# Optimization experiments

Measured on AMD Instinct MI355X. Metric: run time of the kernel, lower is better.

The kernel has to match this reference:

```python
import math
import jax, jax.numpy as jnp
from jax import lax

D_MODEL = 1024
BATCH = 16
SEQ = 2048
DEPTH = 4

GRID_W = 64
CTX_LEN = 256
HEAD_DIM = 64
ROPE_BASE = 10000.0
EPS = 1e-6
Q_BLOCK = 128
N_MOD = 6
D_FF = 4 * D_MODEL
N_EVEN = (DEPTH + 1) // 2
N_ODD = DEPTH // 2

GQA_Q_HEADS = 12
GQA_KV_HEADS = 4
GQA_GROUP = GQA_Q_HEADS // GQA_KV_HEADS
GQA_Q_W = GQA_Q_HEADS * HEAD_DIM
GQA_KV_W = GQA_KV_HEADS * HEAD_DIM
SSM_WIDTH = 256
SSM_GROUP = 16
SSM_GROUPS = SSM_WIDTH // SSM_GROUP
SSM_STATE = 64
SSM_DT_MIN = 0.001
SSM_DT_MAX = 0.1
EVEN_IN_W = GQA_Q_W + 2 * GQA_KV_W + SSM_WIDTH
EVEN_MIX_W = GQA_Q_W + SSM_WIDTH

MLA_HEADS = 8
MLA_Q_RANK = 512
MLA_KV_RANK = 256
MLA_NOPE = 64
MLA_ROPE = 32
MLA_QK = MLA_NOPE + MLA_ROPE
MLA_V = 64
NA_HEADS = 8
NA_W = NA_HEADS * HEAD_DIM
NA_WIN_R = 8
NA_WIN_C = 16
ODD_IN_W = MLA_Q_RANK + MLA_KV_RANK + MLA_ROPE + 3 * NA_W
ODD_MIX_W = MLA_HEADS * MLA_V + NA_W


def rms_norm(x, g):
    xf = x.astype(jnp.float32)
    y = xf * lax.rsqrt(jnp.mean(jnp.square(xf), axis=-1, keepdims=True) + EPS)
    return (y * g.astype(jnp.float32)).astype(x.dtype)


def modulate(x, g, shift, scale):
    return rms_norm(x, g) * (1 + scale) + shift


def axial_rope_tables(n_tokens, rot_dim):
    t = jnp.arange(n_tokens)
    rows = (t // GRID_W).astype(jnp.float32)
    cols = (t % GRID_W).astype(jnp.float32)
    axis_dim = rot_dim // 2
    freqs = ROPE_BASE ** (-jnp.arange(0, axis_dim, 2, dtype=jnp.float32) / axis_dim)
    ang_r = rows[:, None] * freqs
    ang_c = cols[:, None] * freqs
    ang = jnp.concatenate([ang_r, ang_r, ang_c, ang_c], axis=-1)
    return jnp.cos(ang), jnp.sin(ang)


def apply_axial_rope(x, cos, sin):
    xf = x.astype(jnp.float32)
    x1, x2, x3, x4 = jnp.split(xf, 4, axis=-1)
    rot = jnp.concatenate([-x2, x1, -x4, x3], axis=-1)
    return (xf * cos[:, None, :] + rot * sin[:, None, :]).astype(x.dtype)


def blocked_attention(q, k, v, scale):
    b, n = q.shape[:2]
    nb = n // Q_BLOCK
    qb = jnp.swapaxes(q.reshape((b, nb, Q_BLOCK) + q.shape[2:]), 0, 1)

    def one_block(qblk):
        s = jnp.einsum('bqkgd,bskd->bkgqs', qblk, k, preferred_element_type=jnp.float32) * scale
        p = jax.nn.softmax(s, axis=-1).astype(v.dtype)
        return jnp.einsum('bkgqs,bskd->bqkgd', p, v)

    out = lax.map(one_block, qb)
    return jnp.swapaxes(out, 0, 1).reshape((b, n) + out.shape[3:])


def s5_discretize(lam_re, lam_im, log_dt, b_re, b_im):
    f32 = jnp.float32
    lam_re, lam_im = lam_re.astype(f32), lam_im.astype(f32)
    dt = jnp.exp(log_dt.astype(f32))[:, None]
    mag = jnp.exp(lam_re * dt)
    a_re = mag * jnp.cos(lam_im * dt)
    a_im = mag * jnp.sin(lam_im * dt)
    den = jnp.square(lam_re) + jnp.square(lam_im)
    f_re = ((a_re - 1.0) * lam_re + a_im * lam_im) / den
    f_im = (a_im * lam_re - (a_re - 1.0) * lam_im) / den
    b_re, b_im = b_re.astype(f32), b_im.astype(f32)
    bb_re = f_re[..., None] * b_re - f_im[..., None] * b_im
    bb_im = f_re[..., None] * b_im + f_im[..., None] * b_re
    return a_re, a_im, bb_re, bb_im


def _complex_affine_combine(e1, e2):
    a1r, a1i, b1r, b1i = e1
    a2r, a2i, b2r, b2i = e2
    return (a2r * a1r - a2i * a1i, a2r * a1i + a2i * a1r,
            a2r * b1r - a2i * b1i + b2r, a2r * b1i + a2i * b1r + b2i)


def s5_scan(u, a_re, a_im, bb_re, bb_im, h0=None):
    n = u.shape[1]
    bu_re = jnp.einsum('bngp,gsp->bngs', u, bb_re)
    bu_im = jnp.einsum('bngp,gsp->bngs', u, bb_im)
    shape = (1, n) + a_re.shape
    ar = jnp.broadcast_to(a_re, shape)
    ai = jnp.broadcast_to(a_im, shape)
    p_re, p_im, h_re, h_im = lax.associative_scan(_complex_affine_combine, (ar, ai, bu_re, bu_im), axis=1)
    if h0 is not None:
        h0_re, h0_im = h0[0][:, None], h0[1][:, None]
        h_re = h_re + p_re * h0_re - p_im * h0_im
        h_im = h_im + p_re * h0_im + p_im * h0_re
    return h_re, h_im


def s5_readout(h_re, h_im, c_re, c_im):
    return jnp.einsum('bngs,gps->bngp', h_re, c_re) - jnp.einsum('bngs,gps->bngp', h_im, c_im)


def maybe_flip(t, d):
    return t[:, ::-1] if d == 1 else t


def s5_mixer(u_lat, u_ctx, lam_re, lam_im, log_dt, b_re, b_im, c_re, c_im, d_skip, w_glu, b_glu, need_ctx):
    f32 = jnp.float32
    out_dtype = u_lat.dtype

    def grouped(u):
        return u.astype(f32).reshape(u.shape[:2] + (SSM_GROUPS, SSM_GROUP))

    ul, uc = grouped(u_lat), grouped(u_ctx)
    d_g = d_skip.astype(f32).reshape(SSM_GROUPS, SSM_GROUP)
    y_lat = d_g * ul
    y_ctx = d_g * uc if need_ctx else None
    for d in range(2):
        a_re, a_im, bb_re, bb_im = s5_discretize(lam_re[d], lam_im[d], log_dt[d], b_re[d], b_im[d])
        cr, ci = c_re[d].astype(f32), c_im[d].astype(f32)
        hc_re, hc_im = s5_scan(maybe_flip(uc, d), a_re, a_im, bb_re, bb_im)
        hl_re, hl_im = s5_scan(maybe_flip(ul, d), a_re, a_im, bb_re, bb_im, h0=(hc_re[:, -1], hc_im[:, -1]))
        y_lat = y_lat + maybe_flip(s5_readout(hl_re, hl_im, cr, ci), d)
        if need_ctx:
            y_ctx = y_ctx + maybe_flip(s5_readout(hc_re, hc_im, cr, ci), d)
    wg, bg = w_glu.astype(f32), b_glu.astype(f32)

    def glu(y):
        y = jax.nn.gelu(y.reshape(y.shape[:2] + (SSM_WIDTH,)))
        return (y * jax.nn.sigmoid(y @ wg + bg)).astype(out_dtype)

    return glu(y_lat), (glu(y_ctx) if need_ctx else None)


def even_mixer(h_lat, h_ctx, w_in, w_out, g_q, g_k, lam_re, lam_im, log_dt, b_re, b_im, c_re, c_im,
               d_skip, w_glu, b_glu, need_ctx):
    b, n, _ = h_lat.shape
    n_ctx = h_ctx.shape[1]
    cos, sin = axial_rope_tables(n, HEAD_DIM)
    cuts = [GQA_Q_W, GQA_Q_W + GQA_KV_W, GQA_Q_W + 2 * GQA_KV_W]

    def project(h):
        t = h.shape[:2]
        q, k, v, u = jnp.split(h @ w_in, cuts, axis=-1)
        q = rms_norm(q.reshape(t + (GQA_Q_HEADS, HEAD_DIM)), g_q)
        k = rms_norm(k.reshape(t + (GQA_KV_HEADS, HEAD_DIM)), g_k)
        v = v.reshape(t + (GQA_KV_HEADS, HEAD_DIM))
        return q, k, v, u

    def grouped_q(q):
        return q.reshape(q.shape[:2] + (GQA_KV_HEADS, GQA_GROUP, HEAD_DIM))

    q_l, k_l, v_l, u_l = project(h_lat)
    q_c, k_c, v_c, u_c = project(h_ctx)
    q_l = apply_axial_rope(q_l, cos, sin)
    k_l = apply_axial_rope(k_l, cos, sin)
    scale = HEAD_DIM ** -0.5
    att_l = blocked_attention(grouped_q(q_l), jnp.concatenate([k_c, k_l], axis=1),
                              jnp.concatenate([v_c, v_l], axis=1), scale).reshape(b, n, GQA_Q_W)
    ssm_l, ssm_c = s5_mixer(u_l, u_c, lam_re, lam_im, log_dt, b_re, b_im, c_re, c_im, d_skip, w_glu, b_glu, need_ctx)
    out_l = jnp.concatenate([att_l, ssm_l], axis=-1) @ w_out
    out_c = None
    if need_ctx:
        att_c = blocked_attention(grouped_q(q_c), k_c, v_c, scale).reshape(b, n_ctx, GQA_Q_W)
        out_c = jnp.concatenate([att_c, ssm_c], axis=-1) @ w_out
    return out_l, out_c


def neighbourhood_attention(q, k, v, k_ctx, v_ctx, rpb, rows):
    b, n, h, dh = q.shape
    wr = min(NA_WIN_R, rows)
    n_loc = wr * NA_WIN_C
    scale = dh ** -0.5
    kg = k.reshape(b, rows, GRID_W, h, dh)
    vg = v.reshape(b, rows, GRID_W, h, dh)
    qg = jnp.swapaxes(q.reshape(b, rows, GRID_W, h, dh), 0, 1)
    row_start = jnp.clip(jnp.arange(rows) - wr // 2, 0, rows - wr)
    q_col = jnp.arange(GRID_W)
    col_idx = jnp.clip(q_col - NA_WIN_C // 2, 0, GRID_W - NA_WIN_C)[:, None] + jnp.arange(NA_WIN_C)
    col_bias = rpb[:, :, col_idx - q_col[:, None] + (NA_WIN_C - 1)]

    def one_row(args):
        r, q_row = args
        rs = row_start[r]
        kw = lax.dynamic_slice_in_dim(kg, rs, wr, axis=1)[:, :, col_idx]
        vw = lax.dynamic_slice_in_dim(vg, rs, wr, axis=1)[:, :, col_idx]
        bias = jnp.transpose(col_bias[:, rs + jnp.arange(wr) - r + (NA_WIN_R - 1)], (0, 2, 1, 3))
        s_loc = jnp.einsum('bqhd,bjqchd->bhqjc', q_row, kw, preferred_element_type=jnp.float32) * scale + bias
        s_ctx = jnp.einsum('bqhd,bshd->bhqs', q_row, k_ctx, preferred_element_type=jnp.float32) * scale
        s = jnp.concatenate([s_loc.reshape(b, h, GRID_W, n_loc), s_ctx], axis=-1)
        p = jax.nn.softmax(s, axis=-1).astype(v.dtype)
        p_loc = p[..., :n_loc].reshape(b, h, GRID_W, wr, NA_WIN_C)
        return (jnp.einsum('bhqjc,bjqchd->bqhd', p_loc, vw)
                + jnp.einsum('bhqs,bshd->bqhd', p[..., n_loc:], v_ctx))

    out = lax.map(one_row, (jnp.arange(rows), qg))
    return jnp.swapaxes(out, 0, 1).reshape(b, n, h * dh)


def odd_mixer(h_lat, h_ctx, w_in, w_out, g_cq, g_ckv, w_uq, w_ukv, g_mq, g_mk, g_nq, g_nk, rpb, need_ctx):
    b, n, _ = h_lat.shape
    n_ctx = h_ctx.shape[1]
    rows = n // GRID_W
    cos, sin = axial_rope_tables(n, MLA_ROPE)
    c1 = MLA_Q_RANK
    c2 = c1 + MLA_KV_RANK
    c3 = c2 + MLA_ROPE
    cuts = [c1, c2, c3, c3 + NA_W, c3 + 2 * NA_W]

    def project(h):
        t = h.shape[:2]
        cq, ckv, kr, nq, nk, nv = jnp.split(h @ w_in, cuts, axis=-1)
        q = (rms_norm(cq, g_cq) @ w_uq).reshape(t + (MLA_HEADS, MLA_QK))
        kv = (rms_norm(ckv, g_ckv) @ w_ukv).reshape(t + (MLA_HEADS, MLA_NOPE + MLA_V))
        k = jnp.concatenate([kv[..., :MLA_NOPE],
                             jnp.broadcast_to(kr[:, :, None, :], t + (MLA_HEADS, MLA_ROPE))], axis=-1)
        mla = (rms_norm(q, g_mq), rms_norm(k, g_mk), kv[..., MLA_NOPE:])
        na = (rms_norm(nq.reshape(t + (NA_HEADS, HEAD_DIM)), g_nq),
              rms_norm(nk.reshape(t + (NA_HEADS, HEAD_DIM)), g_nk),
              nv.reshape(t + (NA_HEADS, HEAD_DIM)))
        return mla, na

    def rope_tail(t):
# ... rest of the reference not shown
```

## Files before the change

kernel.hip:

```cpp
#include <hip/hip_runtime.h>
#include <hip/hip_cooperative_groups.h>
#include <cstdio>
namespace cg = cooperative_groups;

typedef unsigned short u16;
using bf16x8 = __attribute__((ext_vector_type(8))) short;
using f32x16 = __attribute__((ext_vector_type(16))) float;
using f32x4 = __attribute__((ext_vector_type(4))) float;
typedef __attribute__((ext_vector_type(2))) __bf16 bf2_t;
using u32x4 = __attribute__((ext_vector_type(4))) unsigned;
#define DI __device__ __forceinline__
#define MFMA32(a, b, c) __builtin_amdgcn_mfma_f32_32x32x16_bf16((a), (b), (c), 0, 0, 0)
#define MFMA16(a, b, c) __builtin_amdgcn_mfma_f32_16x16x32_bf16((a), (b), (c), 0, 0, 0)

#ifndef DUP_MASK
#define DUP_MASK 0
#endif
#define DUPN(bit) (((DUP_MASK) >> (bit)) & 1 ? 2 : 1)
constexpr int NTHR = 256;
constexpr int NLAT = 32768, NTOK = 36864, SP = 2304;
constexpr float EPSF = 1e-6f;
constexpr float LOG2E = 1.4426950408889634f;
constexpr int SMEM_BYTES = 73728;
constexpr int CP = 132;

constexpr size_t SZ_EIN = 1536ull * 1024 * 2, SZ_SQ = 1024ull * 1024 * 2, SZ_OIN = 2432ull * 1024 * 2;
constexpr size_t SZ_UQ = 1024ull * 512 * 2, SZ_UKV = 1024ull * 256 * 2, SZ_GLU = 256ull * 256 * 2;
constexpr size_t OFF_EIN = 0;
constexpr size_t OFF_EOUT = OFF_EIN + 2 * SZ_EIN;
constexpr size_t OFF_OIN = OFF_EOUT + 2 * SZ_SQ;
constexpr size_t OFF_OOUT = OFF_OIN + 2 * SZ_OIN;
constexpr size_t OFF_UQ = OFF_OOUT + 2 * SZ_SQ;
constexpr size_t OFF_UKV = OFF_UQ + 2 * SZ_UQ;
constexpr size_t OFF_GLU = OFF_UKV + 2 * SZ_UKV;
constexpr size_t OFF_FF1 = OFF_GLU + 2 * SZ_GLU;
constexpr size_t OFF_FF2 = OFF_FF1 + 4096ull * 1024 * 2;
constexpr size_t OFF_MODV = OFF_FF2 + 4096ull * 1024 * 2;
constexpr size_t OFF_ROPE = OFF_MODV + 4ull * 17 * 6144 * 4;
constexpr size_t OFF_SA = OFF_ROPE + 16384;
constexpr size_t OFF_SAL = OFF_SA + 4096 * 8;
constexpr size_t OFF_SBB = OFF_SAL + 4096 * 8;
constexpr size_t OFF_XC = OFF_SBB + 4096ull * 32 * 4;
constexpr size_t OFF_ABUF = OFF_XC + 4096ull * 1024 * 4;
constexpr size_t OFF_R1 = OFF_ABUF + (size_t)NTOK * 1024 * 2;
constexpr size_t E_Q = OFF_R1;
constexpr size_t E_K = E_Q + 16ull * 12 * SP * 64 * 2;
constexpr size_t E_VT = E_K + 16ull * 4 * SP * 64 * 2;
constexpr size_t E_U = E_VT + 16ull * 4 * SP * 64 * 2;
constexpr size_t E_E = E_U + (size_t)NTOK * 256 * 4;
constexpr size_t E_YG = E_E + 16ull * 16 * 2 * 36 * 64 * 8;
constexpr size_t O_CQ = OFF_R1;
constexpr size_t O_CKV = O_CQ + (size_t)NTOK * 512 * 2;
constexpr size_t O_KR = O_CKV + (size_t)NTOK * 256 * 2;
constexpr size_t O_PS = O_KR + (size_t)NTOK * 32 * 4;
constexpr size_t O_NQ = O_PS + (size_t)NTOK * 8 * 4;
constexpr size_t O_NK = O_NQ + 16ull * 8 * SP * 64 * 2;
constexpr size_t O_NVT = O_NK + 16ull * 8 * SP * 64 * 2;
constexpr size_t O_MQ = O_NVT + 16ull * 8 * SP * 64 * 2;
constexpr size_t O_MK = O_MQ + 16ull * 8 * SP * 96 * 2;
constexpr size_t O_MVT = O_MK + 16ull * 8 * SP * 96 * 2;
constexpr size_t O_END = O_MVT + 16ull * 8 * SP * 64 * 2;
constexpr size_t OFF_H = OFF_R1;

struct P {
  const float *x, *c, *ctx, *c_ctx, *w_mod, *b_mod, *g_norm1, *g_norm2, *w_ff1, *w_ff2;
  const float *e_w_in, *e_w_out, *e_g_q, *e_g_k, *lam_re, *lam_im, *log_dt, *b_re, *b_im, *c_re, *c_im, *ssm_d, *w_glu, *b_glu;
  const float *o_w_in, *o_w_out, *g_cq, *g_ckv, *w_uq, *w_ukv, *g_mq, *g_mk, *g_nq, *g_nk, *rpb;
  float* out;
  char* ws;
};

DI unsigned pack2(float a, float b) { bf2_t v; v[0] = (__bf16)a; v[1] = (__bf16)b; return __builtin_bit_cast(unsigned, v); }
DI u16 f2bf(float a) { __bf16 v = (__bf16)a; return __builtin_bit_cast(u16, v); }
DI float bf2f(u16 v) { return __uint_as_float(((unsigned)v) << 16); }
DI int otid() { int t = threadIdx.x; asm volatile("" : "+v"(t)); return t; }
DI int tok_row(int b, int pos) { return pos < 256 ? NLAT + b * 256 + pos : b * 2048 + pos - 256; }

DI int map_col(int mapk, int n, int N) {
  if (mapk == 0) return n < N ? n : -1;
  if (mapk == 1) { if (n < 768) return n; if (n < 2304) return n + 32; if (n < 2336) return n - 2304 + 768; return -1; }
  int h = n >> 7, jj = n & 127; return jj < 96 ? h * 96 + jj : -1;
}
DI void tr_tile(const float* __restrict__ src, int K, int N, int Npad, int mapk, const float* __restrict__ ks,
                        u16* __restrict__ dst, int tile, char* smem) {
  float* tl = (float*)smem;
  const int tid = otid();
  const int tnn = Npad >> 6;
  const int n0 = (tile % tnn) * 64, k0 = (tile / tnn) * 64;
  const int nn = tid & 63;
  const int sn = map_col(mapk, n0 + nn, N);
#pragma unroll 4
  for (int i = 0; i < 16; ++i) {
    int kk = (tid >> 6) + 4 * i;
    float v = 0.f;
    if (sn >= 0) { v = src[(size_t)(k0 + kk) * N + sn]; if (ks) v *= ks[k0 + kk]; }
    tl[kk * 65 + nn] = v;
  }
  __syncthreads();
#pragma unroll 4
  for (int i = 0; i < 16; ++i) {
    int n2 = (tid >> 6) + 4 * i, kk = tid & 63;
    dst[(size_t)(n0 + n2) * K + k0 + kk] = f2bf(tl[kk * 65 + n2]);
  }
  __syncthreads();
}

DI void ff_convert(const P& p, int layer, char* smem) {
  u16* f1 = (u16*)(p.ws + OFF_FF1);
  u16* f2 = (u16*)(p.ws + OFF_FF2);
  const float* s1 = p.w_ff1 + (size_t)layer * 1024 * 4096;
  const float* s2 = p.w_ff2 + (size_t)layer * 4096 * 1024;
  for (int t = gridDim.x - 1 - blockIdx.x; t < 2048; t += gridDim.x) {
    if (t < 1024) tr_tile(s1, 1024, 4096, 4096, 0, nullptr, f1, t, smem);
    else tr_tile(s2, 4096, 1024, 1024, 0, nullptr, f2, t - 1024, smem);
  }
}

DI void prologue(const P& p, char* smem) {
  const int tid = otid();
  float* modv = (float*)(p.ws + OFF_MODV);
  for (int it = blockIdx.x; it < 384; it += gridDim.x) {
    float* cond = (float*)smem;
    for (int idx = tid; idx < 17 * 1024; idx += NTHR) {
      int bb = idx >> 10, k = idx & 1023;
      float v = bb < 16 ? p.c[bb * 1024 + k] : p.c_ctx[k];
      cond[idx] = v / (1.f + __expf(-v));
    }
    __syncthreads();
    const int l = it / 96, n = (it % 96) * 64 + (tid & 63), kq = tid >> 6;
    float acc[17];
#pragma unroll
    for (int i = 0; i < 17; ++i) acc[i] = 0.f;
    const float* wp = p.w_mod + ((size_t)l * 1024 + kq * 256) * 6144 + n;
    for (int k4 = 0; k4 < 64; ++k4) {
      float w0 = wp[(size_t)(k4 * 4 + 0) * 6144], w1 = wp[(size_t)(k4 * 4 + 1) * 6144];
      float w2 = wp[(size_t)(k4 * 4 + 2) * 6144], w3 = wp[(size_t)(k4 * 4 + 3) * 6144];
#pragma unroll
      for (int bb = 0; bb < 17; ++bb) {
        float4 c4 = *(const float4*)(cond + bb * 1024 + kq * 256 + k4 * 4);
        acc[bb] += c4.x * w0 + c4.y * w1 + c4.z * w2 + c4.w * w3;
      }
    }
    __syncthreads();
    float* red = (float*)smem;
#pragma unroll
    for (int bb = 0; bb < 17; ++bb) red[(kq * 17 + bb) * 64 + (tid & 63)] = acc[bb];
    __syncthreads();
    for (int o = tid; o < 17 * 64; o += NTHR) {
      int bb = o >> 6, nn = o & 63;
      int ncol = (it % 96) * 64 + nn;
      float s = red[(0 * 17 + bb) * 64 + nn] + red[(1 * 17 + bb) * 64 + nn] + red[(2 * 17 + bb) * 64 + nn] + red[(3 * 17 + bb) * 64 + nn];
      modv[((size_t)l * 17 + bb) * 6144 + ncol] = s + p.b_mod[l * 6144 + ncol];
    }
    __syncthreads();
  }
  {
    float* rt = (float*)(p.ws + OFF_ROPE);
    for (int idx = blockIdx.x * NTHR + tid; idx < 1024 + 512; idx += gridDim.x * NTHR) {
      if (idx < 1024) {
        int pos = idx >> 4, i = idx & 15;
        float f = powf(10000.f, -(float)(2 * i) / 32.f);
        float a = (float)pos * f;
        rt[idx] = cosf(a); rt[1024 + idx] = sinf(a);
      } else {
        int q = idx - 1024; int pos = q >> 3, i = q & 7;
        float f = powf(10000.f, -(float)(2 * i) / 16.f);
        float a = (float)pos * f;
        rt[2048 + q] = cosf(a); rt[2560 + q] = sinf(a);
      }
    }
    float2* SA = (float2*)(p.ws + OFF_SA);
    float2* SAL = (float2*)(p.ws + OFF_SAL);
    float* SBB = (float*)(p.ws + OFF_SBB);
    for (int idx = blockIdx.x * NTHR + tid; idx < 4096; idx += gridDim.x * NTHR) {
      float lre = p.lam_re[idx], lim = p.lam_im[idx];
      float dt = expf(p.log_dt[idx >> 6]);
      float mag = expf(lre * dt);
      float are = mag * cosf(lim * dt), aim = mag * sinf(lim * dt);
      float den = lre * lre + lim * lim;
      float fre = ((are - 1.f) * lre + aim * lim) / den;
      float fim = (aim * lre - (are - 1.f) * lim) / den;
      SA[idx] = make_float2(are, aim);
      float pr = are, pi = aim;
#pragma unroll
      for (int q = 0; q < 6; ++q) { float nr = pr * pr - pi * pi, ni = 2.f * pr * pi; pr = nr; pi = ni; }
      SAL[idx] = make_float2(pr, pi);
#pragma unroll
      for (int q = 0; q < 16; ++q) {
        float br = p.b_re[(size_t)idx * 16 + q], bi = p.b_im[(size_t)idx * 16 + q];
        SBB[(size_t)idx * 32 + q] = fre * br - fim * bi;
        SBB[(size_t)idx * 32 + 16 + q] = fre * bi + fim * br;
      }
    }
  }
  for (int t = gridDim.x - 1 - blockIdx.x; t < 3424; t += gridDim.x) {
    int j = t / 1712, r = t % 1712;
    if (r < 384) tr_tile(p.e_w_in + (size_t)j * 1024 * 1536, 1024, 1536, 1536, 0, nullptr, (u16*)(p.ws + OFF_EIN + j * SZ_EIN), r, smem);
    else if (r < 640) tr_tile(p.e_w_out + (size_t)j * 1024 * 1024, 1024, 1024, 1024, 0, nullptr, (u16*)(p.ws + OFF_EOUT + j * SZ_SQ), r - 384, smem);
    else if (r < 1248) tr_tile(p.o_w_in + (size_t)j * 1024 * 2336, 1024, 2336, 2432, 1, nullptr, (u16*)(p.ws + OFF_OIN + j * SZ_OIN), r - 640, smem);
    else if (r < 1504) tr_tile(p.o_w_out + (size_t)j * 1024 * 1024, 1024, 1024, 1024, 0, nullptr, (u16*)(p.ws + OFF_OOUT + j * SZ_SQ), r - 1248, smem);
    else if (r < 1632) tr_tile(p.w_uq + (size_t)j * 512 * 768, 512, 768, 1024, 2, p.g_cq + j * 512, (u16*)(p.ws + OFF_UQ + j * SZ_UQ), r - 1504, smem);
    else if (r < 1696) tr_tile(p.w_ukv + (size_t)j * 256 * 1024, 256, 1024, 1024, 0, p.g_ckv + j * 256, (u16*)(p.ws + OFF_UKV + j * SZ_UKV), r - 1632, smem);
    else tr_tile(p.w_glu + (size_t)j * 256 * 256, 256, 256, 256, 0, nullptr, (u16*)(p.ws + OFF_GLU + j * SZ_GLU), r - 1696, smem);
  }
}

DI void norm_phase(const float* __restrict__ xl, const float* __restrict__ xc, const float* __restrict__ g,
                           const float* __restrict__ modl, int shift_i, int scale_i, int nrows, u16* __restrict__ dst) {
  const int tid_ = otid();
  const int lane = tid_ & 63;
  const int gw = blockIdx.x * 4 + (tid_ >> 6);
  for (int R = gw; R < nrows; R += gridDim.x * 4) {
    const float* src = R < NLAT ? xl + (size_t)R * 1024 : xc + (size_t)(R - NLAT) * 1024;
    const int mrow = R < NLAT ? (R >> 11) : 16;
    float4 v[4];
    float ss = 0.f;
#pragma unroll
    for (int i = 0; i < 4; ++i) {
      v[i] = *(const float4*)(src + lane * 4 + 256 * i);
      ss += v[i].x * v[i].x + v[i].y * v[i].y + v[i].z * v[i].z + v[i].w * v[i].w;
    }
#pragma unroll
    for (int o = 32; o >= 1; o >>= 1) ss += __shfl_xor(ss, o);
    const float rstd = rsqrtf(ss * (1.f / 1024.f) + EPSF);
    const float* sh = modl + (size_t)mrow * 6144 + shift_i * 1024;
    const float* sc = modl + (size_t)mrow * 6144 + scale_i * 1024;
#pragma unroll
    for (int i = 0; i < 4; ++i) {
      int col = lane * 4 + 256 * i;
      float4 gg = *(const float4*)(g + col), s4 = *(const float4*)(sh + col), c4 = *(const float4*)(sc + col);
      float y0 = v[i].x * rstd * gg.x * (1.f + c4.x) + s4.x;
      float y1 = v[i].y * rstd * gg.y * (1.f + c4.y) + s4.y;
      float y2 = v[i].z * rstd * gg.z * (1.f + c4.z) + s4.z;
      float y3 = v[i].w * rstd * gg.w * (1.f + c4.w) + s4.w;
      uint2 o2; o2.x = pack2(y0, y1); o2.y = pack2(y2, y3);
      *(uint2*)(dst + (size_t)R * 1024 + col) = o2;
    }
  }
}

enum { EPI_EVEN_IN = 0, EPI_ODD_IN, EPI_UQ, EPI_UKV, EPI_GLU, EPI_RESID, EPI_RELU2 };

struct EpiArgs {
  int j;
  const float* gate;
  const float* src_lat; const float* src_ctx; float* dst_lat; float* dst_ctx;
};

DI void store16(u16* dst, const float* y) {
  uint4 a, b;
  a.x = pack2(y[0], y[1]); a.y = pack2(y[2], y[3]); a.z = pack2(y[4], y[5]); a.w = pack2(y[6], y[7]);
  b.x = pack2(y[8], y[9]); b.y = pack2(y[10], y[11]); b.z = pack2(y[12], y[13]); b.w = pack2(y[14], y[15]);
  *(uint4*)dst = a; *(uint4*)(dst + 8) = b;
}
DI void load16(const float* s, float* v) {
#pragma unroll
  for (int q = 0; q < 4; ++q) { float4 t = *(const float4*)(s + 4 * q); v[4 * q] = t.x; v[4 * q + 1] = t.y; v[4 * q + 2] = t.z; v[4 * q + 3] = t.w; }
}

DI void epi_head64(const P& p, const float* Cs, int b, int pos0, bool isctx, const float* __restrict__ g, bool rope,
                   u16* __restrict__ dstbase, int H, int head0) {
  const int tid = otid(), sub = tid & 7, hh = sub >> 2, jq = sub & 3;
  const float* rt = (const float*)(p.ws + OFF_ROPE);
#pragma unroll 1
  for (int pass = 0; pass < 4; ++pass) {
    const int row = pass * 32 + (tid >> 3);
    float v[16], pv[16];
    load16(Cs + row * CP + 16 * sub, v);
    float ss = 0.f;
#pragma unroll
    for (int i = 0; i < 16; ++i) ss += v[i] * v[i];
    ss += __shfl_xor(ss, 1); ss += __shfl_xor(ss, 2);
    const float rs = rsqrtf(ss * (1.f / 64.f) + EPSF);
#pragma unroll
    for (int i = 0; i < 16; ++i) v[i] = v[i] * rs * g[16 * jq + i];
    const int pos = pos0 + row;
    if (rope && !isctx) {
      load16(Cs + row * CP + 16 * (sub ^ 1), pv);
      const int lp = pos - 256;
      const int ti = (jq < 2) ? (lp >> 6) : (lp & 63);
      const float sgn = (jq & 1) ? 1.f : -1.f;
#pragma unroll
      for (int i = 0; i < 16; ++i) {
        float pn = pv[i] * rs * g[16 * (jq ^ 1) + i];
        float cs = rt[ti * 16 + i], sn = rt[1024 + ti * 16 + i];
        v[i] = v[i] * cs + sgn * pn * sn;
      }
    }
    store16(dstbase + (((size_t)b * H + head0 + hh) * SP + pos) * 64 + 16 * jq, v);
  }
}

DI void epi_vt(const float* Cs, int b, int pos0, u16* __restrict__ dstbase, int H, int head0, int c0, int ncols, float mul_unused) {
  const int tid = otid();
  const int cl = tid % ncols, tg = tid / ncols, ngrp = NTHR / ncols;
  const int col = c0 + cl;
  const int head = head0 + (cl >> 6), d = cl & 63;
  u16* drow = dstbase + (((size_t)b * H + head) * 64 + d) * SP + pos0;
  for (int tk = tg; tk < 16; tk += ngrp) {
    float y[8];
#pragma unroll
    for (int e = 0; e < 8; ++e) y[e] = Cs[(tk * 8 + e) * CP + col];
    uint4 a; a.x = pack2(y[0], y[1]); a.y = pack2(y[2], y[3]); a.z = pack2(y[4], y[5]); a.w = pack2(y[6], y[7]);
    *(uint4*)(drow + tk * 8) = a;
  }
}

template <int EPI>
DI void epilogue(const P& p, const EpiArgs& ea, float* Cs, int mtile, int ntile) {
  const int tid = otid();
  const int m0 = mtile * 128, n0 = ntile * 128;
  const bool isctx = m0 >= NLAT;
  const int b = isctx ? ((m0 - NLAT) >> 8) : (m0 >> 11);
  const int pos0 = isctx ? ((m0 - NLAT) & 255) : 256 + (m0 & 2047);
  const int mrow = isctx ? 16 : b;
  char* ws = p.ws;
  if (EPI == EPI_RESID || EPI == EPI_RELU2 || EPI == EPI_GLU) {
    const int c4 = (tid & 31) * 4;
    const int n = n0 + c4;
#pragma unroll 2
    for (int pass = 0; pass < 16; ++pass) {
      const int row = pass * 8 + (tid >> 5);
      const int R = m0 + row;
      float4 a = *(const float4*)(Cs + row * CP + c4);
      if (EPI == EPI_RESID) {
        const float* src = isctx ? ea.src_ctx + (size_t)(R - NLAT) * 1024 : ea.src_lat + (size_t)R * 1024;
        float* dst = isctx ? ea.dst_ctx + (size_t)(R - NLAT) * 1024 : ea.dst_lat + (size_t)R * 1024;
        float4 xv = *(const float4*)(src + n);
        float4 gv = *(const float4*)(ea.gate + (size_t)mrow * 6144 + n);
        float4 o; o.x = xv.x + gv.x * a.x; o.y = xv.y + gv.y * a.y; o.z = xv.z + gv.z * a.z; o.w = xv.w + gv.w * a.w;
        *(float4*)(dst + n) = o;
      } else if (EPI == EPI_RELU2) {
        float r0 = fmaxf(a.x, 0.f), r1 = fmaxf(a.y, 0.f), r2 = fmaxf(a.z, 0.f), r3 = fmaxf(a.w, 0.f);
        uint2 o; o.x = pack2(r0 * r0, r1 * r1); o.y = pack2(r2 * r2, r3 * r3);
        *(uint2*)((u16*)(ws + OFF_H) + (size_t)R * 4096 + n) = o;
      } else {
        const u16* yg = (const u16*)(ws + E_YG) + (size_t)R * 256 + n;
        uint2 yv = *(const uint2*)yg;
        float4 bg = *(const float4*)(p.b_glu + ea.j * 256 + n);
        float y0 = __uint_as_float(yv.x << 16), y1 = __uint_as_float(yv.x & 0xffff0000u);
        float y2 = __uint_as_float(yv.y << 16), y3 = __uint_as_float(yv.y & 0xffff0000u);
        float o0 = y0 / (1.f + __expf(-(a.x + bg.x))), o1 = y1 / (1.f + __expf(-(a.y + bg.y)));
        float o2 = y2 / (1.f + __expf(-(a.z + bg.z))), o3 = y3 / (1.f + __expf(-(a.w + bg.w)));
        uint2 o; o.x = pack2(o0, o1); o.y = pack2(o2, o3);
        *(uint2*)((u16*)(ws + OFF_ABUF) + (size_t)R * 1024 + 768 + n) = o;
      }
    }
  } else if (EPI == EPI_EVEN_IN) {
    if (ntile < 6) epi_head64(p, Cs, b, pos0, isctx, p.e_g_q + ea.j * 64, true, (u16*)(ws + E_Q), 12, ntile * 2);
    else if (ntile < 8) epi_head64(p, Cs, b, pos0, isctx, p.e_g_k + ea.j * 64, true, (u16*)(ws + E_K), 4, (ntile - 6) * 2);
    else if (ntile < 10) epi_vt(Cs, b, pos0, (u16*)(ws + E_VT), 4, (ntile - 8) * 2, 0, 128, 1.f);
    else {
      const int c4 = (tid & 31) * 4;
      float* U = (float*)(ws + E_U);
      for (int pass = 0; pass < 16; ++pass) {
        const int row = pass * 8 + (tid >> 5);
        *(float4*)(U + (size_t)(m0 + row) * 256 + (ntile - 10) * 128 + c4) = *(const float4*)(Cs + row * CP + c4);
      }
    }
  } else if (EPI == EPI_ODD_IN) {
    if (ntile < 6) {
      const int c4 = (tid & 31) * 4;
      float* PS = (float*)(ws + O_PS);
      for (int pass = 0; pass < 16; ++pass) {
        const int row = pass * 8 + (tid >> 5);
        const int R = m0 + row;
        float4 a = *(const float4*)(Cs + row * CP + c4);
        float ss = a.x * a.x + a.y * a.y + a.z * a.z + a.w * a.w;
#pragma unroll
        for (int o = 16; o >= 1; o >>= 1) ss += __shfl_xor(ss, o);
        if ((tid & 31) == 0) PS[(size_t)R * 8 + ntile] = ss;
        uint2 o; o.x = pack2(a.x, a.y); o.y = pack2(a.z, a.w);
        if (ntile < 4) *(uint2*)((u16*)(ws + O_CQ) + (size_t)R * 512 + n0 + c4) = o;
        else *(uint2*)((u16*)(ws + O_CKV) + (size_t)R * 256 + (n0 - 512) + c4) = o;
      }
    } else if (ntile < 10) epi_head64(p, Cs, b, pos0, isctx, p.g_nq + ea.j * 64, false, (u16*)(ws + O_NQ), 8, (ntile - 6) * 2);
    else if (ntile < 14) epi_head64(p, Cs, b, pos0, isctx, p.g_nk + ea.j * 64, false, (u16*)(ws + O_NK), 8, (ntile - 10) * 2);
    else if (ntile < 18) epi_vt(Cs, b, pos0, (u16*)(ws + O_NVT), 8, (ntile - 14) * 2, 0, 128, 1.f);
    else {
// ... 159 lines not shown
  constexpr int NKK = DQK / 16;
  constexpr int KCH = DQK / 32;
  const int tid = otid(), lane = tid & 63, w = tid >> 6, r = lane & 31, h = lane >> 5;
  u16* Ks = (u16*)smem;
  u16* Vs = (u16*)(smem + 13312);
  float* rpbs = (float*)(smem + 22528);
  const int grp_heads = HQ / HK;
  const int nqb = 16 + (do_ctx ? 2 : 0);
  const int upg = grp_heads * nqb;
  const int total = 16 * HK * upg;
  const float sl2 = scale * LOG2E;
  for (int u = blockIdx.x; u < total; u += gridDim.x) {
    const int xcd = u & 7, L = u >> 3;
    const int grp = (L / upg) * 8 + xcd, wi = L % upg;
    const int b = grp / HK, hk = grp % HK;
    const int hq = hk * grp_heads + wi / nqb, qb = wi % nqb;
    const bool lat = qb < 16;
    const int qpos0 = lat ? 256 + 128 * qb : 128 * (qb - 16);
    int ntiles = lat ? 36 : 4;
    int rs0 = 0, rw = 0, rsw = 0;
    if (NA && lat) {
      int r0 = 2 * qb;
      rs0 = min(max(r0 - 4, 0), 24);
      int rs1 = min(max(r0 + 1 - 4, 0), 24);
      ntiles = 4 + (rs1 + 8 - rs0);
      rw = r0 + (w >> 1);
      rsw = min(max(rw - 4, 0), 24);
    }
    const int qpos = qpos0 + w * 32 + r;
    bf16x8 qf[NKK];
    {
      const u16* qp = Q + (((size_t)b * HQ + hq) * SP + qpos) * DQK + 8 * h;
#pragma unroll
      for (int kk = 0; kk < NKK; ++kk) qf[kk] = *(const bf16x8*)(qp + 16 * kk);
    }
    f32x16 o0, o1;
#pragma unroll
    for (int i = 0; i < 16; ++i) { o0[i] = 0.f; o1[i] = 0.f; }
    float m = -1e30f, l = 0.f;
    const u16* kbase = Kb + ((size_t)b * HK + hk) * SP * DQK;
    const u16* vbase = Vt + ((size_t)b * HK + hk) * 64 * SP;
    uint4 rk0, rk1, rk2 = make_uint4(0, 0, 0, 0), rv0, rv1;
#define KPOS_OF(i) ((NA && lat && (i) >= 4) ? 256 + 64 * (rs0 + (i) - 4) : 64 * (i))
#define ATT_GLOAD(kp) do { \
      rk0 = *(const uint4*)(kbase + (size_t)(kp) * DQK + tid * 8); \
      rk1 = *(const uint4*)(kbase + (size_t)(kp) * DQK + (tid + 256) * 8); \
      if (KCH > 2) rk2 = *(const uint4*)(kbase + (size_t)(kp) * DQK + (tid + 512) * 8); \
      rv0 = *(const uint4*)(vbase + (size_t)(tid >> 3) * SP + (kp) + (tid & 7) * 8); \
      rv1 = *(const uint4*)(vbase + (size_t)((tid >> 3) + 32) * SP + (kp) + (tid & 7) * 8); } while (0)
    { const int kp0 = KPOS_OF(0); ATT_GLOAD(kp0); }
    for (int ti = 0; ti < ntiles; ++ti) {
      __syncthreads();
      { int c = tid; *(uint4*)(Ks + (c / (DQK / 8)) * KP + (c % (DQK / 8)) * 8) = rk0; }
      { int c = tid + 256; *(uint4*)(Ks + (c / (DQK / 8)) * KP + (c % (DQK / 8)) * 8) = rk1; }
      if (KCH > 2) { int c = tid + 512; *(uint4*)(Ks + (c / (DQK / 8)) * KP + (c % (DQK / 8)) * 8) = rk2; }
      *(uint4*)(Vs + (tid >> 3) * 72 + (tid & 7) * 8) = rv0;
      *(uint4*)(Vs + ((tid >> 3) + 32) * 72 + (tid & 7) * 8) = rv1;
      if (NA && ti == 0) { for (int q = tid; q < 465; q += NTHR) rpbs[q] = rpb[hq * 465 + q]; }
      __syncthreads();
      if (ti + 1 < ntiles) { const int kp1 = KPOS_OF(ti + 1); ATT_GLOAD(kp1); }
      bool active = true;
      int jrow = 0;
      if (NA && lat && ti >= 4) { jrow = rs0 + ti - 4; active = (jrow >= rsw) && (jrow < rsw + 8); }
      if (active) {
        f32x16 s0, s1;
#pragma unroll
        for (int i = 0; i < 16; ++i) { s0[i] = 0.f; s1[i] = 0.f; }
#pragma unroll
        for (int kk = 0; kk < NKK; ++kk) {
          bf16x8 k0 = *(const bf16x8*)(Ks + r * KP + 16 * kk + 8 * h);
          bf16x8 k1 = *(const bf16x8*)(Ks + (32 + r) * KP + 16 * kk + 8 * h);
          s0 = MFMA32(k0, qf[kk], s0);
          s1 = MFMA32(k1, qf[kk], s1);
        }
        if (NA && lat && ti >= 4) {
          const int qc = (w & 1) * 32 + r;
          const int cs = min(max(qc - 8, 0), 48);
          const float* brow = rpbs + (jrow - rw + 7) * 31 + (15 - qc);
#pragma unroll
          for (int i = 0; i < 16; ++i) {
            int kc0 = (i & 3) + 8 * (i >> 2) + 4 * h, kc1 = kc0 + 32;
            bool v0 = (kc0 >= cs) && (kc0 < cs + 16), v1 = (kc1 >= cs) && (kc1 < cs + 16);
            float b0 = v0 ? brow[kc0] : 0.f, b1 = v1 ? brow[kc1] : 0.f;
            s0[i] = v0 ? (s0[i] * sl2 + b0 * LOG2E) : -1e30f;
            s1[i] = v1 ? (s1[i] * sl2 + b1 * LOG2E) : -1e30f;
          }
        } else {
#pragma unroll
          for (int i = 0; i < 16; ++i) { s0[i] *= sl2; s1[i] *= sl2; }
        }
        float tm = s0[0];
#pragma unroll
        for (int i = 1; i < 16; ++i) tm = fmaxf(tm, s0[i]);
#pragma unroll
        for (int i = 0; i < 16; ++i) tm = fmaxf(tm, s1[i]);
        tm = fmaxf(tm, __shfl_xor(tm, 32));
        const float mn = fmaxf(m, tm);
        const float alpha = __builtin_amdgcn_exp2f(m - mn);
        m = mn;
        float ps = 0.f;
#pragma unroll
        for (int i = 0; i < 16; ++i) { s0[i] = __builtin_amdgcn_exp2f(s0[i] - mn); ps += s0[i]; s1[i] = __builtin_amdgcn_exp2f(s1[i] - mn); ps += s1[i]; }
        l = l * alpha + ps;
#pragma unroll
        for (int i = 0; i < 16; ++i) { o0[i] *= alpha; o1[i] *= alpha; }
#pragma unroll
        for (int kt = 0; kt < 2; ++kt) {
#pragma unroll
          for (int sp = 0; sp < 2; ++sp) {
            u32x4 pu;
            pu[0] = pack2(kt ? s1[8 * sp + 0] : s0[8 * sp + 0], kt ? s1[8 * sp + 1] : s0[8 * sp + 1]);
            pu[1] = pack2(kt ? s1[8 * sp + 2] : s0[8 * sp + 2], kt ? s1[8 * sp + 3] : s0[8 * sp + 3]);
            pu[2] = pack2(kt ? s1[8 * sp + 4] : s0[8 * sp + 4], kt ? s1[8 * sp + 5] : s0[8 * sp + 5]);
            pu[3] = pack2(kt ? s1[8 * sp + 6] : s0[8 * sp + 6], kt ? s1[8 * sp + 7] : s0[8 * sp + 7]);
            const bf16x8 pfv = __builtin_bit_cast(bf16x8, pu);
            const int ko = 32 * kt + 16 * sp + 4 * h;
            const uint2 a0 = *(const uint2*)(Vs + r * 72 + ko), a1 = *(const uint2*)(Vs + r * 72 + ko + 8);
            const uint2 c0 = *(const uint2*)(Vs + (32 + r) * 72 + ko), c1 = *(const uint2*)(Vs + (32 + r) * 72 + ko + 8);
            u32x4 vau, vbu;
            vau[0] = a0.x; vau[1] = a0.y; vau[2] = a1.x; vau[3] = a1.y;
            vbu[0] = c0.x; vbu[1] = c0.y; vbu[2] = c1.x; vbu[3] = c1.y;
            const bf16x8 vav = __builtin_bit_cast(bf16x8, vau), vbv = __builtin_bit_cast(bf16x8, vbu);
            o0 = MFMA32(vav, pfv, o0);
            o1 = MFMA32(vbv, pfv, o1);
          }
        }
      }
    }
    l += __shfl_xor(l, 32);
    const float inv = 1.f / l;
    const int R = tok_row(b, qpos);
    u16* op = mix + (size_t)R * 1024 + coloff + hq * 64 + 4 * h;
#pragma unroll
    for (int g4 = 0; g4 < 4; ++g4) {
      uint2 a, c;
      a.x = pack2(o0[4 * g4] * inv, o0[4 * g4 + 1] * inv); a.y = pack2(o0[4 * g4 + 2] * inv, o0[4 * g4 + 3] * inv);
      c.x = pack2(o1[4 * g4] * inv, o1[4 * g4 + 1] * inv); c.y = pack2(o1[4 * g4 + 2] * inv, o1[4 * g4 + 3] * inv);
      *(uint2*)(op + 8 * g4) = a;
      *(uint2*)(op + 32 + 8 * g4) = c;
    }
  }
  __syncthreads();
}

DI void s5_pass1(const P& p, int j, char* smem) {
  const int tid = otid(), lane = tid & 63, w = tid >> 6;
  const float* U = (const float*)(p.ws + E_U);
  float2* E = (float2*)(p.ws + E_E);
  const float2* SA = (const float2*)(p.ws + OFF_SA);
  const float* SBB = (const float*)(p.ws + OFF_SBB);
  float* us = (float*)smem + w * 1024;
  for (int item = blockIdx.x; item < 4608; item += gridDim.x) {
    const int unit = item * 4 + w;
    const int c = unit % 36; const int t1 = unit / 36; const int dir = t1 & 1; const int t2 = t1 >> 1; const int g = t2 & 15; const int b = t2 >> 4;
#pragma unroll
    for (int i = 0; i < 4; ++i) {
      int idx = lane + 64 * i; int step = idx >> 2, quad = idx & 3;
      int tau = 64 * c + step;
      int pos = dir ? (tau < 256 ? 255 - tau : 2559 - tau) : tau;
      int row = tok_row(b, pos);
      *(float4*)(us + step * 16 + quad * 4) = *(const float4*)(U + (size_t)row * 256 + 16 * g + 4 * quad);
    }
    const int tidx = ((j * 2 + dir) * 16 + g) * 64 + lane;
    const float2 a = SA[tidx];
    float bbr[16], bbi[16];
#pragma unroll
    for (int q = 0; q < 4; ++q) {
      float4 t = *(const float4*)(SBB + (size_t)tidx * 32 + 4 * q); bbr[4 * q] = t.x; bbr[4 * q + 1] = t.y; bbr[4 * q + 2] = t.z; bbr[4 * q + 3] = t.w;
      float4 t2_ = *(const float4*)(SBB + (size_t)tidx * 32 + 16 + 4 * q); bbi[4 * q] = t2_.x; bbi[4 * q + 1] = t2_.y; bbi[4 * q + 2] = t2_.z; bbi[4 * q + 3] = t2_.w;
    }
    __builtin_amdgcn_wave_barrier();
    float hr = 0.f, hi = 0.f;
#pragma unroll 4
    for (int step = 0; step < 64; ++step) {
      float bur = 0.f, bui = 0.f;
#pragma unroll
      for (int q = 0; q < 4; ++q) {
        float4 uv = *(const float4*)(us + step * 16 + 4 * q);
        bur += bbr[4 * q] * uv.x + bbr[4 * q + 1] * uv.y + bbr[4 * q + 2] * uv.z + bbr[4 * q + 3] * uv.w;
        bui += bbi[4 * q] * uv.x + bbi[4 * q + 1] * uv.y + bbi[4 * q + 2] * uv.z + bbi[4 * q + 3] * uv.w;
      }
      float nr = a.x * hr - a.y * hi + bur;
      float ni = a.x * hi + a.y * hr + bui;
      hr = nr; hi = ni;
    }
    E[((((size_t)b * 16 + g) * 2 + dir) * 36 + c) * 64 + lane] = make_float2(hr, hi);
    __syncthreads();
  }
}

DI void s5_pass2(const P& p, int j, char* smem) {
  const int tid = otid(), lane = tid & 63, w = tid >> 6;
  const float* U = (const float*)(p.ws + E_U);
  const float2* E = (const float2*)(p.ws + E_E);
  const float2* SA = (const float2*)(p.ws + OFF_SA);
  const float2* SAL = (const float2*)(p.ws + OFF_SAL);
  const float* SBB = (const float*)(p.ws + OFF_SBB);
  u16* YG = (u16*)(p.ws + E_YG);
  char* wb = smem + w * 12544;
  float* us = (float*)wb; u16* Hs = (u16*)(wb + 4096); float* ys = (float*)(wb + 4096 + 4352);
  const int pcol = lane & 15, fq = lane >> 4;
  for (int item = blockIdx.x; item < 4608; item += gridDim.x) {
    const int Pc = item % 36; const int t1 = item / 36; const int gp = t1 & 7; const int b = t1 >> 3;
    const int g = gp * 2 + (w >> 1), dir = w & 1;
#pragma unroll
    for (int i = 0; i < 4; ++i) {
      int idx = lane + 64 * i; int k = idx >> 2, quad = idx & 3;
      int lt = dir ? 63 - k : k;
      int row = tok_row(b, 64 * Pc + lt);
      *(float4*)(us + k * 16 + quad * 4) = *(const float4*)(U + (size_t)row * 256 + 16 * g + 4 * quad);
    }
    const int tidx = ((j * 2 + dir) * 16 + g) * 64 + lane;
    const float2 a = SA[tidx], aL = SAL[tidx];
    float bbr[16], bbi[16];
#pragma unroll
    for (int q = 0; q < 4; ++q) {
      float4 t = *(const float4*)(SBB + (size_t)tidx * 32 + 4 * q); bbr[4 * q] = t.x; bbr[4 * q + 1] = t.y; bbr[4 * q + 2] = t.z; bbr[4 * q + 3] = t.w;
      float4 t2_ = *(const float4*)(SBB + (size_t)tidx * 32 + 16 + 4 * q); bbi[4 * q] = t2_.x; bbi[4 * q + 1] = t2_.y; bbi[4 * q + 2] = t2_.z; bbi[4 * q + 3] = t2_.w;
    }
    const int c = dir ? (Pc < 4 ? 3 - Pc : 39 - Pc) : Pc;
    float hr = 0.f, hi = 0.f;
    {
      const float2* Eb = E + ((((size_t)b * 16 + g) * 2 + dir) * 36) * 64 + lane;
      for (int cc = 0; cc < c; ++cc) {
        float2 e = Eb[(size_t)cc * 64];
        float nr = aL.x * hr - aL.y * hi + e.x;
        float ni = aL.x * hi + aL.y * hr + e.y;
        hr = nr; hi = ni;
      }
    }
    bf16x8 cf[4];
    {
      const size_t cbase = ((size_t)((j * 2 + dir) * 16 + g) * 16 + pcol) * 64;
#pragma unroll
      for (int ks = 0; ks < 4; ++ks) {
        const float* src = (ks < 2 ? p.c_re : p.c_im) + cbase + 32 * (ks & 1) + 8 * fq;
        float4 t0 = *(const float4*)src, t1_ = *(const float4*)(src + 4);
        const float sg = ks < 2 ? 1.f : -1.f;
        u32x4 cu;
        cu[0] = pack2(sg * t0.x, sg * t0.y); cu[1] = pack2(sg * t0.z, sg * t0.w);
        cu[2] = pack2(sg * t1_.x, sg * t1_.y); cu[3] = pack2(sg * t1_.z, sg * t1_.w);
        cf[ks] = __builtin_bit_cast(bf16x8, cu);
      }
    }
    __builtin_amdgcn_wave_barrier();
#pragma unroll 1
    for (int sub = 0; sub < 4; ++sub) {
#pragma unroll 4
      for (int k16 = 0; k16 < 16; ++k16) {
        const int k = sub * 16 + k16;
        float bur = 0.f, bui = 0.f;
#pragma unroll
        for (int q = 0; q < 4; ++q) {
          float4 uv = *(const float4*)(us + k * 16 + 4 * q);
          bur += bbr[4 * q] * uv.x + bbr[4 * q + 1] * uv.y + bbr[4 * q + 2] * uv.z + bbr[4 * q + 3] * uv.w;
          bui += bbi[4 * q] * uv.x + bbi[4 * q + 1] * uv.y + bbi[4 * q + 2] * uv.z + bbi[4 * q + 3] * uv.w;
        }
        float nr = a.x * hr - a.y * hi + bur;
        float ni = a.x * hi + a.y * hr + bui;
        hr = nr; hi = ni;
        Hs[k16 * 136 + lane] = f2bf(hr);
        Hs[k16 * 136 + 64 + lane] = f2bf(hi);
      }
      __builtin_amdgcn_wave_barrier();
      f32x4 acc = {0.f, 0.f, 0.f, 0.f};
#pragma unroll
      for (int ks = 0; ks < 4; ++ks) {
        bf16x8 af = *(const bf16x8*)(Hs + pcol * 136 + 32 * ks + 8 * fq);
        acc = MFMA16(af, cf[ks], acc);
      }
#pragma unroll
      for (int jj = 0; jj < 4; ++jj) {
        int k = sub * 16 + 4 * fq + jj;
        int lt = dir ? 63 - k : k;
        ys[lt * 16 + pcol] = acc[jj];
      }
      __builtin_amdgcn_wave_barrier();
    }
    __syncthreads();
#pragma unroll
    for (int i = 0; i < 8; ++i) {
      int idx = tid + 256 * i; int gi = idx >> 10, lt = (idx >> 4) & 63, pp = idx & 15;
      const char* w0 = smem + (2 * gi) * 12544; const char* w1 = smem + (2 * gi + 1) * 12544;
      const int gg = gp * 2 + gi;
      float y = ((const float*)(w0 + 8448))[lt * 16 + pp] + ((const float*)(w1 + 8448))[lt * 16 + pp]
              + p.ssm_d[j * 256 + 16 * gg + pp] * ((const float*)w0)[lt * 16 + pp];
      float t = 0.7978845608028654f * (y + 0.044715f * y * y * y);
      float ge = 0.5f * y * (1.f + tanhf(t));
      int row = tok_row(b, 64 * Pc + lt);
      YG[(size_t)row * 256 + 16 * gg + pp] = f2bf(ge);
    }
    __syncthreads();
  }
}

__global__ void __launch_bounds__(NTHR, 2) fwd_megakernel(P p) {
  __shared__ __attribute__((aligned(16))) char smem[SMEM_BYTES];
  cg::grid_group grid = cg::this_grid();
  char* ws = p.ws;
  float* XC = (float*)(ws + OFF_XC);
  u16* ABUF = (u16*)(ws + OFF_ABUF);
  const float* modv = (const float*)(ws + OFF_MODV);

  for (int dd = 0; dd < DUPN(3); ++dd) prologue(p, smem);
  grid.sync();

  for (int layer = 0; layer < 4; ++layer) {
    const int j = layer >> 1;
    const bool need_ctx = layer < 3;
    const float* xs_lat = layer == 0 ? p.x : p.out;
    const float* xs_ctx = layer == 0 ? p.ctx : XC;
    const float* modl = modv + (size_t)layer * 17 * 6144;
    EpiArgs ea;
    ea.j = j; ea.gate = modl + 2 * 1024; ea.src_lat = xs_lat; ea.src_ctx = xs_ctx; ea.dst_lat = p.out; ea.dst_ctx = XC;

    for (int dd = 0; dd < DUPN(3); ++dd) norm_phase(xs_lat, xs_ctx, p.g_norm1 + layer * 1024, modl, 0, 1, NTOK, ABUF);
    for (int dd = 0; dd < DUPN(3); ++dd) ff_convert(p, layer, smem);
    grid.sync();

    if ((layer & 1) == 0) {
      for (int dd = 0; dd < DUPN(0); ++dd) gemm_phase<EPI_EVEN_IN>(p, ABUF, (const u16*)(ws + OFF_EIN + j * SZ_EIN), 1024, 288, 12, 6, ea, smem);
      grid.sync();
      for (int dd = 0; dd < DUPN(2); ++dd) s5_pass1(p, j, smem);
      for (int dd = 0; dd < DUPN(1); ++dd) attn_phase<64, false>((const u16*)(ws + E_Q), (const u16*)(ws + E_K), (const u16*)(ws + E_VT), 12, 4, 0.125f, ABUF, 0, need_ctx, nullptr, smem);
      grid.sync();
      for (int dd = 0; dd < DUPN(2); ++dd) s5_pass2(p, j, smem);
      grid.sync();
      for (int dd = 0; dd < DUPN(0); ++dd) gemm_phase<EPI_GLU>(p, (const u16*)(ws + E_YG), (const u16*)(ws + OFF_GLU + j * SZ_GLU), 256, 288, 2, 6, ea, smem);
      grid.sync();
    } else {
      for (int dd = 0; dd < DUPN(0); ++dd) gemm_phase<EPI_ODD_IN>(p, ABUF, (const u16*)(ws + OFF_OIN + j * SZ_OIN), 1024, 288, 19, 6, ea, smem);
      grid.sync();
      for (int dd = 0; dd < DUPN(0); ++dd) gemm_phase<EPI_UQ>(p, (const u16*)(ws + O_CQ), (const u16*)(ws + OFF_UQ + j * SZ_UQ), 512, 288, 8, 6, ea, smem);
      for (int dd = 0; dd < DUPN(0); ++dd) gemm_phase<EPI_UKV>(p, (const u16*)(ws + O_CKV), (const u16*)(ws + OFF_UKV + j * SZ_UKV), 256, 288, 8, 6, ea, smem);
      for (int dd = 0; dd < DUPN(1); ++dd) attn_phase<64, true>((const u16*)(ws + O_NQ), (const u16*)(ws + O_NK), (const u16*)(ws + O_NVT), 8, 8, 0.125f, ABUF, 512, need_ctx,
                           p.rpb + (size_t)j * 8 * 465, smem);
      grid.sync();
      for (int dd = 0; dd < DUPN(1); ++dd) attn_phase<96, false>((const u16*)(ws + O_MQ), (const u16*)(ws + O_MK), (const u16*)(ws + O_MVT), 8, 8, 0.10206207261596577f, ABUF, 0,
                            need_ctx, nullptr, smem);
      grid.sync();
    }
    const int mt = need_ctx ? 288 : 256;
    const int band = need_ctx ? 6 : 8;
    gemm_phase<EPI_RESID>(p, ABUF, (const u16*)(ws + ((layer & 1) ? OFF_OOUT : OFF_EOUT) + j * SZ_SQ), 1024, mt, 8, band, ea, smem);
    grid.sync();
    for (int dd = 0; dd < DUPN(3); ++dd) norm_phase(p.out, XC, p.g_norm2 + layer * 1024, modl, 3, 4, need_ctx ? NTOK : NLAT, ABUF);
    grid.sync();
    for (int dd = 0; dd < DUPN(0); ++dd) gemm_phase<EPI_RELU2>(p, ABUF, (const u16*)(ws + OFF_FF1), 1024, mt, 32, band, ea, smem);
    grid.sync();
    ea.gate = modl + 5 * 1024; ea.src_lat = p.out; ea.src_ctx = XC;
    gemm_phase<EPI_RESID>(p, (const u16*)(ws + OFF_H), (const u16*)(ws + OFF_FF2), 4096, mt, 8, band, ea, smem);
    grid.sync();
  }
}

extern "C" void kernel_launch(void* const* d_in, const int* in_sizes, int n_in, void* d_out, int out_size, void* d_ws, size_t ws_size,
                              hipStream_t stream) {
  static int grid_blocks = 0;
  if (!grid_blocks) {
    int dev = 0, cus = 0, per_cu = 0;
    hipGetDevice(&dev);
    hipDeviceGetAttribute(&cus, hipDeviceAttributeMultiprocessorCount, dev);
    hipOccupancyMaxActiveBlocksPerMultiprocessor(&per_cu, fwd_megakernel, NTHR, 0);
    if (per_cu > 2) per_cu = 2;
    if (per_cu < 1) per_cu = 1;
    grid_blocks = cus * per_cu;
    grid_blocks &= ~7;
  }
  P p{};
  const float** f = (const float**)&p;
  for (int i = 0; i < 35; ++i) f[i] = (const float*)d_in[i];
  p.out = (float*)d_out;
  p.ws = (char*)d_ws;
  void* args[] = {&p};
  hipError_t e = hipLaunchCooperativeKernel((void*)fwd_megakernel, dim3(grid_blocks), dim3(NTHR), args, 0, stream);
  if (e != hipSuccess) fprintf(stderr, "cooperative launch failed: %s (grid %d)\n", hipGetErrorString(e), grid_blocks);
}
```

Before: 10.04 ms.

## Replace cooperative grid.sync with hierarchical per-XCD atomic barrier

```diff
diff --git a/kernel.hip b/kernel.hip
--- a/kernel.hip
+++ b/kernel.hip
@@ -40,7 +40,8 @@
 constexpr size_t OFF_SA = OFF_ROPE + 16384;
 constexpr size_t OFF_SAL = OFF_SA + 4096 * 8;
 constexpr size_t OFF_SBB = OFF_SAL + 4096 * 8;
-constexpr size_t OFF_XC = OFF_SBB + 4096ull * 32 * 4;
+constexpr size_t OFF_BAR = OFF_SBB + 4096ull * 32 * 4;
+constexpr size_t OFF_XC = OFF_BAR + 16384;
 constexpr size_t OFF_ABUF = OFF_XC + 4096ull * 1024 * 4;
 constexpr size_t OFF_R1 = OFF_ABUF + (size_t)NTOK * 1024 * 2;
 constexpr size_t E_Q = OFF_R1;
@@ -73,8 +74,72 @@
 DI unsigned pack2(float a, float b) { bf2_t v; v[0] = (__bf16)a; v[1] = (__bf16)b; return __builtin_bit_cast(unsigned, v); }
 DI u16 f2bf(float a) { __bf16 v = (__bf16)a; return __builtin_bit_cast(u16, v); }
 DI float bf2f(u16 v) { return __uint_as_float(((unsigned)v) << 16); }
+#define GSYNC() do { for (int dd_ = 0; dd_ < DUPN(4); ++dd_) xcd_barrier(xb); } while (0)
 DI int otid() { int t = threadIdx.x; asm volatile("" : "+v"(t)); return t; }
 DI int tok_row(int b, int pos) { return pos < 256 ? NLAT + b * 256 + pos : b * 2048 + pos - 256; }
+
+
+#define XB_TMO      128
+#define XB_XCNT(j)  (256  + 64 * (j))
+#define XB_XSUB(j)  (1280 + 64 * (j))
+#define XB_XGEN(j)  (2304 + 64 * (j))
+#define XB_TOP      3328
+#define XB_TOPGEN   3392
+#define XCD_BAR_WORDS 3456
+#define XB_SPIN_CAP (1u << 22)
+#define LAS __attribute__((address_space(3)))
+DI unsigned xb_ld(unsigned* p) { return __hip_atomic_load(p, __ATOMIC_RELAXED, __HIP_MEMORY_SCOPE_AGENT); }
+DI unsigned xb_add(unsigned* p, unsigned v) { return __hip_atomic_fetch_add(p, v, __ATOMIC_RELAXED, __HIP_MEMORY_SCOPE_AGENT); }
+DI unsigned xb_xcc_id() { return (unsigned)__builtin_amdgcn_s_getreg((3 << 11) | 20) & 0xFu; }
+#define XB_SPIN(cond, bar) do { unsigned _sp = 0; while (cond) { __builtin_amdgcn_s_sleep(1); \
+    if ((++_sp & 255u) == 0u) { if (xb_ld(&(bar)[XB_TMO])) break; if (_sp > XB_SPIN_CAP) { atomicAdd(&(bar)[XB_TMO], 1u); break; } } } } while (0)
+struct XcdBarrier { unsigned* bar; unsigned x; volatile LAS unsigned* st; };
+DI XcdBarrier xcd_barrier_post(unsigned* bar, volatile LAS unsigned* st) {
+  XcdBarrier b; b.bar = bar; b.x = xb_xcc_id(); b.st = st;
+  if (threadIdx.x == 0) (void)xb_add(&bar[XB_XCNT(b.x)], 1u);
+  return b;
+}
+DI void xcd_barrier_complete(unsigned* bar, unsigned x, unsigned& nloc, unsigned& nx) {
+  const unsigned G = gridDim.x * gridDim.y * gridDim.z;
+  unsigned sum, cnt, mine, sp = 0u;
+  for (;;) {
+    sum = 0u; cnt = 0u; mine = 0u;
+#pragma unroll
+    for (unsigned j = 0; j < 16; ++j) { const unsigned c = xb_ld(&bar[XB_XCNT(j)]); sum += c; cnt += (c > 0u) ? 1u : 0u; mine = (j == x) ? c : mine; }
+    if (sum == G) break;
+    __builtin_amdgcn_s_sleep(1);
+    if ((++sp & 255u) == 0u) { if (xb_ld(&bar[XB_TMO])) break; if (sp > XB_SPIN_CAP) { atomicAdd(&bar[XB_TMO], 1u); break; } }
+  }
+  nloc = mine > 0u ? mine : 1u; nx = cnt > 0u ? cnt : 1u;
+}
+DI void xcd_barrier(const XcdBarrier& b) {
+  asm volatile("s_waitcnt vmcnt(0)" ::: "memory");
+  __syncthreads();
+  if (threadIdx.x == 0) {
+    unsigned* bar = b.bar;
+    __builtin_amdgcn_s_waitcnt(0);
+    unsigned nloc = b.st[0], nx = b.st[1];
+    if (nloc == 0u) { xcd_barrier_complete(bar, b.x, nloc, nx); b.st[0] = nloc; b.st[1] = nx; }
+    const unsigned old = xb_add(&bar[XB_XSUB(b.x)], 1u);
+    const unsigned gen = old / nloc;
+    if (old + 1u == (gen + 1u) * nloc) {
+      __builtin_amdgcn_fence(__ATOMIC_RELEASE, "agent");
+      asm volatile("s_waitcnt vmcnt(0)" ::: "memory");
+      const unsigned og = xb_add(&bar[XB_TOP], 1u);
+      const unsigned tg = og / nx;
+      if (og + 1u == (tg + 1u) * nx) xb_add(&bar[XB_TOPGEN], 1u);
+      else XB_SPIN(xb_ld(&bar[XB_TOPGEN]) == tg, bar);
+      __builtin_amdgcn_fence(__ATOMIC_ACQUIRE, "agent");
+      xb_add(&bar[XB_XGEN(b.x)], 1u);
+      asm volatile("s_waitcnt vmcnt(0)" ::: "memory");
+    } else {
+      XB_SPIN(xb_ld(&bar[XB_XGEN(b.x)]) == gen, bar);
+      __builtin_amdgcn_fence(__ATOMIC_ACQUIRE, "agent");
+      asm volatile("s_waitcnt vmcnt(0)" ::: "memory");
+    }
+  }
+  __syncthreads();
+}
 
 DI int map_col(int mapk, int n, int N) {
   if (mapk == 0) return n < N ? n : -1;
@@ -840,8 +905,13 @@
   u16* ABUF = (u16*)(ws + OFF_ABUF);
   const float* modv = (const float*)(ws + OFF_MODV);
 
+  __shared__ uint4 xb_words;
+  unsigned* barw = (unsigned*)(ws + OFF_BAR);
+  if (threadIdx.x == 0) xb_words = make_uint4(0u, 0u, 0u, 0u);
+  if (blockIdx.x == 0) { for (int i = threadIdx.x; i < XCD_BAR_WORDS; i += NTHR) barw[i] = 0u; }
   for (int dd = 0; dd < DUPN(3); ++dd) prologue(p, smem);
   grid.sync();
+  XcdBarrier xb = xcd_barrier_post(barw, (volatile LAS unsigned*)&xb_words);
 
   for (int layer = 0; layer < 4; ++layer) {
     const int j = layer >> 1;
@@ -854,41 +924,41 @@
 
     for (int dd = 0; dd < DUPN(3); ++dd) norm_phase(xs_lat, xs_ctx, p.g_norm1 + layer * 1024, modl, 0, 1, NTOK, ABUF);
     for (int dd = 0; dd < DUPN(3); ++dd) ff_convert(p, layer, smem);
-    grid.sync();
+    GSYNC();
 
     if ((layer & 1) == 0) {
       for (int dd = 0; dd < DUPN(0); ++dd) gemm_phase<EPI_EVEN_IN>(p, ABUF, (const u16*)(ws + OFF_EIN + j * SZ_EIN), 1024, 288, 12, 6, ea, smem);
-      grid.sync();
+      GSYNC();
       for (int dd = 0; dd < DUPN(2); ++dd) s5_pass1(p, j, smem);
       for (int dd = 0; dd < DUPN(1); ++dd) attn_phase<64, false>((const u16*)(ws + E_Q), (const u16*)(ws + E_K), (const u16*)(ws + E_VT), 12, 4, 0.125f, ABUF, 0, need_ctx, nullptr, smem);
-      grid.sync();
+      GSYNC();
       for (int dd = 0; dd < DUPN(2); ++dd) s5_pass2(p, j, smem);
-      grid.sync();
+      GSYNC();
       for (int dd = 0; dd < DUPN(0); ++dd) gemm_phase<EPI_GLU>(p, (const u16*)(ws + E_YG), (const u16*)(ws + OFF_GLU + j * SZ_GLU), 256, 288, 2, 6, ea, smem);
-      grid.sync();
+      GSYNC();
     } else {
       for (int dd = 0; dd < DUPN(0); ++dd) gemm_phase<EPI_ODD_IN>(p, ABUF, (const u16*)(ws + OFF_OIN + j * SZ_OIN), 1024, 288, 19, 6, ea, smem);
-      grid.sync();
+      GSYNC();
       for (int dd = 0; dd < DUPN(0); ++dd) gemm_phase<EPI_UQ>(p, (const u16*)(ws + O_CQ), (const u16*)(ws + OFF_UQ + j * SZ_UQ), 512, 288, 8, 6, ea, smem);
       for (int dd = 0; dd < DUPN(0); ++dd) gemm_phase<EPI_UKV>(p, (const u16*)(ws + O_CKV), (const u16*)(ws + OFF_UKV + j * SZ_UKV), 256, 288, 8, 6, ea, smem);
       for (int dd = 0; dd < DUPN(1); ++dd) attn_phase<64, true>((const u16*)(ws + O_NQ), (const u16*)(ws + O_NK), (const u16*)(ws + O_NVT), 8, 8, 0.125f, ABUF, 512, need_ctx,
                            p.rpb + (size_t)j * 8 * 465, smem);
-      grid.sync();
+      GSYNC();
       for (int dd = 0; dd < DUPN(1); ++dd) attn_phase<96, false>((const u16*)(ws + O_MQ), (const u16*)(ws + O_MK), (const u16*)(ws + O_MVT), 8, 8, 0.10206207261596577f, ABUF, 0,
                             need_ctx, nullptr, smem);
-      grid.sync();
+      GSYNC();
     }
     const int mt = need_ctx ? 288 : 256;
     const int band = need_ctx ? 6 : 8;
     gemm_phase<EPI_RESID>(p, ABUF, (const u16*)(ws + ((layer & 1) ? OFF_OOUT : OFF_EOUT) + j * SZ_SQ), 1024, mt, 8, band, ea, smem);
-    grid.sync();
+    GSYNC();
     for (int dd = 0; dd < DUPN(3); ++dd) norm_phase(p.out, XC, p.g_norm2 + layer * 1024, modl, 3, 4, need_ctx ? NTOK : NLAT, ABUF);
-    grid.sync();
+    GSYNC();
     for (int dd = 0; dd < DUPN(0); ++dd) gemm_phase<EPI_RELU2>(p, ABUF, (const u16*)(ws + OFF_FF1), 1024, mt, 32, band, ea, smem);
-    grid.sync();
+    GSYNC();
     ea.gate = modl + 5 * 1024; ea.src_lat = p.out; ea.src_ctx = XC;
     gemm_phase<EPI_RESID>(p, (const u16*)(ws + OFF_H), (const u16*)(ws + OFF_FF2), 4096, mt, 8, band, ea, smem);
-    grid.sync();
+    GSYNC();
   }
 }
 
```

After: 8.875 ms. 1.13x faster.
